# Kernel optimization log

Hardware: AMD Instinct MI355X
Metric: run time of the kernel (lower is better)

The kernel has to match this reference:

```python
"""Interleaved hybrid backbone for a diffusion / flow-matching generator over latent tokens.

Layer i uses token mixer (i mod 2): 0 = bidirectional Conformer convolution module,
1 = bidirectional multi-scale retention (RetNet, chunkwise-recurrent form). Every layer is
followed by a dense SwiGLU FFN. All sub-layers are pre-RMSNorm with adaLN modulation
(shift, scale, gate from SiLU(c) for latent tokens, SiLU(c_ctx) for context tokens) and plain
residual adds; one final RMSNorm on the latent stream.

The context sequence is an un-noised prefix of the same trunk (same weights). Context tokens
read only context tokens; latent tokens read all context tokens and all latent tokens:
  * convolution module: context and latent are two separate sequences (zero padding each);
  * retention: one context scan per direction, and each latent scan starts from its own
    direction's final context state.

Inputs:  x (BATCH, SEQ, D_MODEL), c (BATCH, D_MODEL), ctx (BATCH, CTX_LEN, D_MODEL),
         c_ctx (D_MODEL,), plus per-layer parameters stacked along a leading layer axis.
Output:  latent stream (BATCH, SEQ, D_MODEL).
"""
import jax, jax.numpy as jnp
from jax import lax

D_MODEL = 1024
BATCH = 1
SEQ = 16384
DEPTH = 4

CTX_LEN = 256
GRID_W = 64
N_MIXERS = 2
CONV_KERNEL = 31
CONV_PAD = CONV_KERNEL // 2
RET_HEADS = 4
RET_DK = D_MODEL // RET_HEADS
RET_DV = 2 * RET_DK
RET_QK_W = RET_HEADS * RET_DK
RET_V_W = RET_HEADS * RET_DV
RET_IN_W = 2 * RET_QK_W + 3 * RET_V_W
RET_CHUNK = 128
ROPE_BASE = 10000.0
D_FF = -(-8 * D_MODEL // (3 * 256)) * 256
NORM_EPS = 1e-6
LN_EPS = 1e-5


def rms_norm(x, g):
    xf = x.astype(jnp.float32)
    y = xf * lax.rsqrt(jnp.mean(jnp.square(xf), axis=-1, keepdims=True) + NORM_EPS)
    return y.astype(x.dtype) * g


def layer_norm(x, g, b):
    xf = x.astype(jnp.float32)
    mu = jnp.mean(xf, axis=-1, keepdims=True)
    var = jnp.mean(jnp.square(xf - mu), axis=-1, keepdims=True)
    return ((xf - mu) * lax.rsqrt(var + LN_EPS)).astype(x.dtype) * g + b


def swiglu(h, w_in, w_out):
    gt, up = jnp.split(h @ w_in, 2, axis=-1)
    return (jax.nn.silu(gt) * up) @ w_out


def conv_module(h, pw1_w, pw1_b, dw_w, dw_b, ln_g, ln_b, pw2_w, pw2_b):
    """Conformer convolution module on one sequence h (B, T, D)."""
    a, gt = jnp.split(h @ pw1_w + pw1_b, 2, axis=-1)
    u = a * jax.nn.sigmoid(gt)
    u = lax.conv_general_dilated(
        u, dw_w[:, None, :].astype(u.dtype), window_strides=(1,),
        padding=[(CONV_PAD, CONV_PAD)], dimension_numbers=("NWC", "WIO", "NWC"),
        feature_group_count=D_MODEL) + dw_b
    u = jax.nn.silu(layer_norm(u, ln_g, ln_b))
    return u @ pw2_w + pw2_b


def axial_rope(n_rows):
    """2D axial rotary tables (T, RET_DK): first half of dims rotates by row, second by column."""
    row = jnp.repeat(jnp.arange(n_rows, dtype=jnp.float32), GRID_W)
    col = jnp.tile(jnp.arange(GRID_W, dtype=jnp.float32), n_rows)
    quarter = RET_DK // 4
    inv = ROPE_BASE ** (-jnp.arange(quarter, dtype=jnp.float32) / quarter)
    ar = row[:, None] * inv
    ac = col[:, None] * inv
    ang = jnp.concatenate([ar, ar, ac, ac], axis=-1)
    return jnp.cos(ang), jnp.sin(ang)


def apply_rope(t, cos, sin):
    r1, r2, c1, c2 = jnp.split(t, 4, axis=-1)
    rot = jnp.concatenate([-r2, r1, -c2, c1], axis=-1)
    return t * cos[None, :, None, :].astype(t.dtype) + rot * sin[None, :, None, :].astype(t.dtype)


def retention_scan(q, k, v, gamma, state0):
    """Chunkwise-recurrent retention. q, k: (B, H, T, DK); v: (B, H, T, DV); gamma: (H,);
    state0: (B, H, DK, DV) float32. Returns outputs (B, H, T, DV) float32 and final state."""
    b, h, t, _ = q.shape
    n = t // RET_CHUNK

    def chunks(a):
        return jnp.moveaxis(a.astype(jnp.float32).reshape(b, h, n, RET_CHUNK, a.shape[-1]), 2, 0)

    log_g = jnp.log(gamma.astype(jnp.float32))
    idx = jnp.arange(RET_CHUNK, dtype=jnp.float32)
    rel = idx[:, None] - idx[None, :]
    decay_intra = jnp.where(rel >= 0, jnp.exp(jnp.maximum(rel, 0.0)[None] * log_g[:, None, None]), 0.0)
    q_decay = jnp.exp((idx + 1.0)[None, :] * log_g[:, None])
    k_decay = jnp.exp((RET_CHUNK - 1.0 - idx)[None, :] * log_g[:, None])
    chunk_decay = jnp.exp(RET_CHUNK * log_g)[:, None, None]

    def step(state, qkv):
        qc, kc, vc = qkv
        scores = jnp.einsum('bhid,bhjd->bhij', qc, kc) * decay_intra
        out = (jnp.einsum('bhij,bhjv->bhiv', scores, vc)
               + jnp.einsum('bhid,bhdv->bhiv', qc, state) * q_decay[None, :, :, None])
        state = state * chunk_decay + jnp.einsum('bhjd,bhjv->bhdv', kc * k_decay[None, :, :, None], vc)
        return state, out

    state, out = lax.scan(step, state0, (chunks(q), chunks(k), chunks(v)))
    out = jnp.moveaxis(out, 0, 2).reshape(b, h, t, -1)
    return out, state


def head_norm(y):
    y = y * lax.rsqrt(jnp.mean(jnp.square(y), axis=-1, keepdims=True) + NORM_EPS)
    b, h, t, dv = y.shape
    return y.transpose(0, 2, 1, 3).reshape(b, t, h * dv)


def retention_mixer(h_lat, h_ctx, w_in, log2_eps, w_out, cos, sin, need_ctx_out):
    """Bidirectional multi-scale retention with context prefix state carry-over."""
    gamma = 1.0 - jnp.exp2(log2_eps.astype(jnp.float32))

    def project(h, rope):
        b, t, _ = h.shape
        q, k, v, gf, gb = jnp.split(
            h @ w_in, [RET_QK_W, 2 * RET_QK_W, 2 * RET_QK_W + RET_V_W, 2 * RET_QK_W + 2 * RET_V_W], axis=-1)
        q = q.reshape(b, t, RET_HEADS, RET_DK)
        k = k.reshape(b, t, RET_HEADS, RET_DK)
        if rope:
            q = apply_rope(q, cos, sin)
            k = apply_rope(k, cos, sin)
        k = k * (RET_DK ** -0.5)
        v = v.reshape(b, t, RET_HEADS, RET_DV)
        heads = lambda a: a.transpose(0, 2, 1, 3)
        return heads(q), heads(k), heads(v), gf, gb

    flip = lambda a: jnp.flip(a, axis=2)
    q_c, k_c, v_c, gf_c, gb_c = project(h_ctx, False)
    q_l, k_l, v_l, gf_l, gb_l = project(h_lat, True)
    zero = jnp.zeros((h_lat.shape[0], RET_HEADS, RET_DK, RET_DV), jnp.float32)

    yf_c, s_f = retention_scan(q_c, k_c, v_c, gamma[0], zero)
    yb_c, s_b = retention_scan(flip(q_c), flip(k_c), flip(v_c), gamma[1], zero)
    yf_l, _ = retention_scan(q_l, k_l, v_l, gamma[0], s_f)
    yb_l, _ = retention_scan(flip(q_l), flip(k_l), flip(v_l), gamma[1], s_b)

    def merge(yf, yb, gf, gb):
        y = jax.nn.silu(gf) * head_norm(yf).astype(gf.dtype) + jax.nn.silu(gb) * head_norm(yb).astype(gb.dtype)
        return y @ w_out

    out_lat = merge(yf_l, flip(yb_l), gf_l, gb_l)
    out_ctx = merge(yf_c, flip(yb_c), gf_c, gb_c) if need_ctx_out else None
    return out_lat, out_ctx


def setup_inputs(seed: int = 0) -> dict:
    key = jax.random.key(seed)
    ks = jax.random.split(key, 24)
    n_conv = (DEPTH + N_MIXERS - 1) // N_MIXERS
    n_ret = DEPTH // N_MIXERS
    nrm = lambda k, shape, fan_in, s=1.0: jax.random.normal(k, shape, jnp.float32) * (s * fan_in ** -0.5)
    gain = lambda k, shape: 1.0 + 0.02 * jax.random.normal(k, shape, jnp.float32)
    bias = lambda k, shape: 0.02 * jax.random.normal(k, shape, jnp.float32)
    log2_eps = (-5.0 - jnp.arange(RET_HEADS, dtype=jnp.float32))[None, None, :] \
        + 0.1 * jax.random.normal(ks[17], (n_ret, 2, RET_HEADS), jnp.float32)
    return {
        "x": jax.random.normal(ks[0], (BATCH, SEQ, D_MODEL), jnp.float32),
        "c": jax.random.normal(ks[1], (BATCH, D_MODEL), jnp.float32),
        "ctx": jax.random.normal(ks[2], (BATCH, CTX_LEN, D_MODEL), jnp.float32),
        "c_ctx": jax.random.normal(ks[3], (D_MODEL,), jnp.float32),
        "mod_w": nrm(ks[4], (DEPTH, D_MODEL, 6 * D_MODEL), D_MODEL, 0.5),
        "mod_b": bias(ks[5], (DEPTH, 6 * D_MODEL)),
        "norm1_g": gain(ks[6], (DEPTH, D_MODEL)),
        "norm2_g": gain(ks[7], (DEPTH, D_MODEL)),
        "conv_pw1_w": nrm(ks[8], (n_conv, D_MODEL, 2 * D_MODEL), D_MODEL),
        "conv_pw1_b": bias(ks[9], (n_conv, 2 * D_MODEL)),
        "conv_dw_w": nrm(ks[10], (n_conv, CONV_KERNEL, D_MODEL), CONV_KERNEL),
        "conv_dw_b": bias(ks[11], (n_conv, D_MODEL)),
        "conv_ln_g": gain(ks[12], (n_conv, D_MODEL)),
        "conv_ln_b": bias(ks[13], (n_conv, D_MODEL)),
        "conv_pw2_w": nrm(ks[14], (n_conv, D_MODEL, D_MODEL), D_MODEL),
        "conv_pw2_b": bias(ks[15], (n_conv, D_MODEL)),
        "ret_w_in": nrm(ks[16], (n_ret, D_MODEL, RET_IN_W), D_MODEL),
        "ret_log2_eps": log2_eps,
        "ret_w_out": nrm(ks[18], (n_ret, RET_V_W, D_MODEL), RET_V_W),
        "ffn_w_in": nrm(ks[19], (DEPTH, D_MODEL, 2 * D_FF), D_MODEL),
        "ffn_w_out": nrm(ks[20], (DEPTH, D_FF, D_MODEL), D_FF),
        "final_norm_g": gain(ks[21], (D_MODEL,)),
    }


def reference(x, c, ctx, c_ctx, mod_w, mod_b, norm1_g, norm2_g,
              conv_pw1_w, conv_pw1_b, conv_dw_w, conv_dw_b, conv_ln_g, conv_ln_b, conv_pw2_w, conv_pw2_b,
              ret_w_in, ret_log2_eps, ret_w_out, ffn_w_in, ffn_w_out, final_norm_g):
    n_tok = x.shape[1]
    ROWS = n_tok // GRID_W
    cos, sin = axial_rope(ROWS)
    silu_c = jax.nn.silu(c)[:, None, :]
    silu_cc = jax.nn.silu(c_ctx)
    ctx_s = ctx

    for i in range(DEPTH):
        last = i == DEPTH - 1
        j = i // N_MIXERS
        m_lat = jnp.split(silu_c @ mod_w[i] + mod_b[i], 6, axis=-1)
        m_ctx = jnp.split(silu_cc @ mod_w[i] + mod_b[i], 6, axis=-1)
        h_lat = rms_norm(x, norm1_g[i]) * (1 + m_lat[1]) + m_lat[0]

        if i % N_MIXERS == 0:
            conv_args = (conv_pw1_w[j], conv_pw1_b[j], conv_dw_w[j], conv_dw_b[j],
                         conv_ln_g[j], conv_ln_b[j], conv_pw2_w[j], conv_pw2_b[j])
            y_lat = conv_module(h_lat, *conv_args)
            if not last:
                h_ctx = rms_norm(ctx_s, norm1_g[i]) * (1 + m_ctx[1]) + m_ctx[0]
                y_ctx = conv_module(h_ctx, *conv_args)
        else:
            h_ctx = rms_norm(ctx_s, norm1_g[i]) * (1 + m_ctx[1]) + m_ctx[0]
            y_lat, y_ctx = retention_mixer(h_lat, h_ctx, ret_w_in[j], ret_log2_eps[j], ret_w_out[j],
                                           cos, sin, not last)

        x = x + m_lat[2] * y_lat
        x = x + m_lat[5] * swiglu(rms_norm(x, norm2_g[i]) * (1 + m_lat[4]) + m_lat[3], ffn_w_in[i], ffn_w_out[i])
        if not last:
            ctx_s = ctx_s + m_ctx[2] * y_ctx
            ctx_s = ctx_s + m_ctx[5] * swiglu(rms_norm(ctx_s, norm2_g[i]) * (1 + m_ctx[4]) + m_ctx[3],
                                              ffn_w_in[i], ffn_w_out[i])

    return rms_norm(x, final_norm_g)
```

## Files before the change

### kernel.hip

```cpp
#include <hip/hip_runtime.h>
#include <cstdio>
#include <cstdint>
#include <utility>

#ifndef ONE_LAUNCH
#define ONE_LAUNCH 1
#endif

typedef unsigned short bf16_t;
typedef short bf16x8 __attribute__((ext_vector_type(8)));
typedef float f32x4 __attribute__((ext_vector_type(4)));
typedef float f32x2 __attribute__((ext_vector_type(2)));
typedef unsigned u32x2 __attribute__((ext_vector_type(2)));
typedef unsigned u32x4 __attribute__((ext_vector_type(4)));
typedef __bf16 bf16x2_t __attribute__((ext_vector_type(2)));
typedef short s16x4 __attribute__((ext_vector_type(4)));
#define LAS __attribute__((address_space(3)))

constexpr int D = 1024, T = 16384, TC = 256, R = T + TC, NH = 4, DK = 256, DV = 512, QKW = 1024, VW = 2048, INW = 8192, DFF = 2816, FF2 = 5632, CK = 31, DEPTH = 4;
constexpr int NSLOT = 33;
constexpr float NORM_EPS = 1e-6f, LN_EPS = 1e-5f;

constexpr size_t MiB = 1u << 20, KiB = 1u << 10;
constexpr size_t WS_CTL = 0, CTL_ZERO_BYTES = 1 * MiB;
// ... 43 lines not shown
    const int Gp = (quarter >> 1) * 4 + (idx >> 4), i = (quarter & 1) * 16 + (idx & 15);
    return part * 1024 + h * 256 + 32 * Gp + i;
}
__device__ __forceinline__ int perm_any(int mode, int n, int H) { return mode == 0 ? n : (mode == 1 ? perm_glu(n, H) : perm_win(n)); }

struct Args { const float* in[22]; float* out; unsigned char* ws; int ph_lo, ph_hi; };

struct Ctx {
    LAS unsigned char* lds;
    int tid, lane, wave, G, bid;
    const float* const* in; float* out; unsigned char* ws;
};

__device__ __forceinline__ void relane(Ctx& C) {
    int wv = C.wave; asm volatile("" : "+s"(wv)); int ln = (int)__builtin_amdgcn_mbcnt_hi(~0u, __builtin_amdgcn_mbcnt_lo(~0u, 0u)); asm volatile("" : "+v"(ln));
    int bd = C.bid, gg = C.G; asm volatile("" : "+s"(bd), "+s"(gg));
    C.wave = wv; C.lane = ln; C.tid = wv * 64 + ln; C.bid = bd; C.G = gg;
}
template <int VSILU, bool NTL = true  >
__device__ __forceinline__ void gemv2_unit(Ctx& C, const float* W, int N, int n0, const float* v0, const float* v1, const float* bias, float* o0, float* o1, int pmode, int H) {
    LAS float* red = (LAS float*)C.lds;
    const int c4 = C.tid & 15, ks = C.tid >> 4;
    f32x4 a0 = {0.f, 0.f, 0.f, 0.f}, a1 = {0.f, 0.f, 0.f, 0.f};
#pragma unroll 8
    for (int i = 0; i < 32; ++i) {
        const int k = ks * 32 + i;
        const f32x4 w = NTL ? __builtin_nontemporal_load((const f32x4*)(W + (size_t)k * N + n0 + 4 * c4)) : *(const f32x4*)(W + (size_t)k * N + n0 + 4 * c4);
        float x0 = v0[k], x1 = v1[k];
        if (VSILU) { x0 = siluf(x0); x1 = siluf(x1); }
        a0 += w * x0; a1 += w * x1;
    }
#pragma unroll
    for (int e = 0; e < 4; ++e) { red[(ks * 2 + 0) * 64 + 4 * c4 + e] = a0[e]; red[(ks * 2 + 1) * 64 + 4 * c4 + e] = a1[e]; }
    __syncthreads();
    if (C.tid < 128) {
        const int s = C.tid >> 6, col = C.tid & 63; float sum = 0.f;
#pragma unroll 8
        for (int k2 = 0; k2 < 32; ++k2) sum += red[(k2 * 2 + s) * 64 + col];
        const int n = n0 + col; if (bias) sum += bias[n];
        (s ? o1 : o0)[perm_any(pmode, n, H)] = sum;
    }
    __syncthreads();
}

struct PrepItem { const float* W; bf16_t* WT; const float* sg; const float* sm; int K, N, pmode, H, k0, n0; };
__device__ __forceinline__ bool prep_decode(Ctx& C, int i, int part, int it, PrepItem& P) {
    const int j = i >> 1; const bool conv = (i & 1) == 0;
    const int I_A = (part & 1) ? (conv ? 16 * 64 : 16 * 256) : 0, I_A2 = (part & 4) ? (conv ? 16 * 32 : 32 * 32) : 0, I_F1 = (part & 2) ? 16 * 176 : 0, I_F2 = (part & 2) ? 44 * 32 : 0;
    if (it >= I_A + I_A2 + I_F1 + I_F2) return false;
    int r = it; P.sg = nullptr; P.sm = nullptr;
    if (r < I_A) { if (conv) { P.W = C.in[8] + (size_t)j * 1024 * 2048; P.K = 1024; P.N = 2048; P.pmode = 1; P.H = 1024; } else { P.W = C.in[16] + (size_t)j * 1024 * 8192; P.K = 1024; P.N = 8192; P.pmode = 2; P.H = 0; }
                   P.WT = (bf16_t*)(C.ws + WS_WA); P.sg = C.in[6] + i * 1024; P.sm = (const float*)(C.ws + WS_MODV) + (i * 2) * 6144 + 1024; }
    else if ((r -= I_A) < I_A2) { if (conv) { P.W = C.in[14] + (size_t)j * 1024 * 1024; P.K = 1024; } else { P.W = C.in[18] + (size_t)j * 2048 * 1024; P.K = 2048; }
                   P.N = 1024; P.pmode = 0; P.H = 0; P.WT = (bf16_t*)(C.ws + WS_WA2); }
    else if ((r -= I_A2) < I_F1) { P.W = C.in[19] + (size_t)i * 1024 * FF2; P.K = 1024; P.N = FF2; P.pmode = 1; P.H = DFF; P.WT = (bf16_t*)(C.ws + WS_WF1); P.sg = C.in[7] + i * 1024; P.sm = (const float*)(C.ws + WS_MODV) + (i * 2) * 6144 + 4096; }
    else { r -= I_F1; P.W = C.in[20] + (size_t)i * DFF * 1024; P.K = DFF; P.N = 1024; P.pmode = 0; P.H = 0; P.WT = (bf16_t*)(C.ws + WS_WF2); }
    const int nblk = P.N / 32; P.k0 = 64 * (r / nblk); P.n0 = 32 * (r % nblk);
    return true;
}
__device__ __forceinline__ void prep_layer(Ctx& C, int i, int part, int cu_lo) {
    if (C.bid < cu_lo) return;
    LAS float* scr = (LAS float*)(C.lds + C.wave * 16384);
    const int gw = (C.bid - cu_lo) * 8 + C.wave, NGW = (C.G - cu_lo) * 8, lane = C.lane;
    PrepItem P, Pn; f32x4 v[8], vn[8]; float sk[8], skn[8];
    bool have = prep_decode(C, i, part, gw, P);
    if (have) {
#pragma unroll
        for (int q = 0; q < 8; ++q) { const int k = P.k0 + 8 * q + (lane >> 3); v[q] = __builtin_nontemporal_load((const f32x4*)(P.W + (size_t)k * P.N + P.n0 + 4 * (lane & 7))); sk[q] = P.sg ? P.sg[k] * (1.f + P.sm[k]) : 1.f; }
    }
    for (int it = gw; have; it += NGW) {
        const bool havn = prep_decode(C, i, part, it + NGW, Pn);
        if (havn) {
#pragma unroll
            for (int q = 0; q < 8; ++q) { const int k = Pn.k0 + 8 * q + (lane >> 3); vn[q] = __builtin_nontemporal_load((const f32x4*)(Pn.W + (size_t)k * Pn.N + Pn.n0 + 4 * (lane & 7))); skn[q] = Pn.sg ? Pn.sg[k] * (1.f + Pn.sm[k]) : 1.f; }
        }
#pragma unroll
        for (int q = 0; q < 8; ++q) { LAS float* d = scr + (8 * q + (lane >> 3)) * 33 + 4 * (lane & 7); d[0] = v[q][0] * sk[q]; d[1] = v[q][1] * sk[q]; d[2] = v[q][2] * sk[q]; d[3] = v[q][3] * sk[q]; }
        asm volatile("s_waitcnt lgkmcnt(0)" ::: "memory");
        const int c = lane & 7;
        const int rA = P.pmode ? 32 * (c >> 2) + 4 * (c & 3) : 8 * c, rB = P.pmode ? rA + 16 : rA + 4;
#pragma unroll
        for (int jj = 0; jj < 4; ++jj) { const int n = (lane >> 3) + 8 * jj; const LAS float* sp = scr + rA * 33 + n; const LAS float* sq = scr + rB * 33 + n;
            u32x4 o; o.x = pk2(sp[0 * 33], sp[1 * 33]); o.y = pk2(sp[2 * 33], sp[3 * 33]); o.z = pk2(sq[0 * 33], sq[1 * 33]); o.w = pk2(sq[2 * 33], sq[3 * 33]);
            *(u32x4*)(P.WT + (size_t)perm_any(P.pmode, P.n0 + n, P.H) * P.K + P.k0 + 8 * c) = o; }
        asm volatile("s_waitcnt lgkmcnt(0)" ::: "memory");
        P = Pn; have = havn;
#pragma unroll
        for (int q = 0; q < 8; ++q) { v[q] = vn[q]; sk[q] = skn[q]; }
    }
}

__device__ __forceinline__ float row_rs(const float* stats, int row, int fq) {
    const f32x4 p = *(const f32x4*)(stats + (size_t)row * 16 + 4 * fq);
    float s = (p[0] + p[1]) + (p[2] + p[3]);
    s += __shfl_xor(s, 16); s += __shfl_xor(s, 32);
    return __builtin_amdgcn_rsqf(s * (1.0f / 1024.0f) + NORM_EPS);
}
struct EpiGLU {
    static constexpr bool STATS = false, NEEDRS = true, PAIR2 = true, CVPRE = false;
    unsigned char* ws; int cvoff  , cvstride  , outoff  , ldo, act;
    float* stats;
    __device__ __forceinline__ float row_begin(int row, int fq) const { return row_rs((const float*)(ws + WS_STATS), row, fq); }
    __device__ __forceinline__ float item(int row, int colp, f32x4 v0, f32x4 v1, float rs) const {
        const float* cv = (const float*)ws + cvoff + (row < T ? 0 : cvstride);
        const f32x4 ca = *(const f32x4*)(cv + colp), cg = *(const f32x4*)(cv + colp + 16);
        float o[4];
#pragma unroll
        for (int e = 0; e < 4; ++e) { const float a = rs * v0[e] + ca[e], g = rs * v1[e] + cg[e]; o[e] = act == 0 ? a * sigmf(g) : siluf(a) * g; }
        const int oc = 128 * (colp >> 8) + 32 * ((colp >> 5) & 3) + 8 * ((colp >> 2) & 3) + 4 * ((colp >> 7) & 1);
        u32x2 w; w.x = pk2(o[0], o[1]); w.y = pk2(o[2], o[3]);
        *(u32x2*)((bf16_t*)(ws + outoff) + (size_t)row * ldo + oc) = w;
        return 0.f;
    }
    struct CV { f32x4 ca0, cg0, ca1, cg1; };
// ... 215 lines not shown
    PG8_WAIT_V(0);
    if constexpr (!ALIGN_EPI) { if (wr == 0) PG8_BAR; }
    PG8_BAR;
    if constexpr (Epi::AFTER_DRAIN) { E.fused(acc, cur, wr, wc, fr, fq, lds, wid, lane); S.done(cur); }
#undef PG8_SA
#undef PG8_SB
#undef PG8_STAGE
#undef PG8_LDA
#undef PG8_LDB
#undef PG8_MMA
#undef PG8_WAIT_V
#undef PG8_WAIT_L
#undef PG8_BAR
#undef PG8_SCHED
}
}

template <class E0> struct EpiAdapt {
    static constexpr bool PERM = false, AFTER_DRAIN = false;
    E0 e; int col_base;
    __device__ __forceinline__ void operator()(const pg8::f32x4 (&acc)[2][2][4][2], const pg8::Unit& u, int wr, int wc, int fr, int fq) const {
        auto cvv = [&]() { if constexpr (E0::PAIR2) return e.load_cv(u.pm * 256, col_base + u.pn * 256 + wc * 32 + 4 * fq); else return 0; }();
        auto cvw = [&]() { if constexpr (E0::CVPRE) return e.load_cvw(u.pm * 256, col_base + u.pn * 256 + wc * 32 + 4 * fq); else return 0; }();
        float rs8[2][4];
#pragma unroll
        for (int ai = 0; ai < 2; ++ai)
#pragma unroll
            for (int m = 0; m < 4; ++m) rs8[ai][m] = e.row_begin(u.pm * 256 + ai * 128 + wr * 64 + m * 16 + fr, fq);
#pragma unroll
        for (int ai = 0; ai < 2; ++ai)
#pragma unroll
            for (int m = 0; m < 4; ++m) {
                const int row = u.pm * 256 + ai * 128 + wr * 64 + m * 16 + fr;
                const float rs = rs8[ai][m];
                float ss = 0.f;
                if constexpr (E0::PAIR2) e.item2(row, col_base + u.pn * 256 + wc * 32 + 4 * fq, acc[ai][0][m][0], acc[ai][0][m][1], acc[ai][1][m][0], acc[ai][1][m][1], rs, cvv);
                else if constexpr (E0::CVPRE) {
#pragma unroll
                    for (int bj = 0; bj < 2; ++bj) ss += e.item_cv(row, col_base + u.pn * 256 + bj * 128 + wc * 32 + 4 * fq, acc[ai][bj][m][0], acc[ai][bj][m][1], rs, cvw.c[bj][0], cvw.c[bj][1]);
                } else {
#pragma unroll
                    for (int bj = 0; bj < 2; ++bj) ss += e.item(row, col_base + u.pn * 256 + bj * 128 + wc * 32 + 4 * fq, acc[ai][bj][m][0], acc[ai][bj][m][1], rs);
                }
                if constexpr (E0::STATS) { ss += __shfl_xor(ss, 16); ss += __shfl_xor(ss, 32); if (fq == 0) e.stats[(size_t)row * 16 + (col_base >> 6) + u.pn * 4 + wc] = ss; }
            }
    }
};
struct EpiResBig {
    static constexpr bool PERM = false, AFTER_DRAIN = false;
    EpiRes e; LAS unsigned char* lds; bool first  , f32out  ;
    template <bool FIRST>
// ... 33 lines not shown
        }
    }
    __device__ __forceinline__ void operator()(const pg8::f32x4 (&acc)[2][2][4][2], const pg8::Unit& u, int wr, int wc, int fr, int fq) const {
        LAS float* cvec = (LAS float*)(lds + 131072 + 2048 + (wr * 4 + wc) * 512);
        {   const int l = fq * 16 + fr, col = u.pn * 256 + 128 * (l >> 5) + wc * 32 + (l & 31);
            const float mgv = ((const float*)e.ws + e.mgoff)[col];
            float bv = 0.f; if (e.bias) bv = e.bias[col];
            cvec[l] = mgv; cvec[64 + l] = bv; }
        if (first) { half<true>(acc, u, 0, wr, wc, fr, fq, cvec); half<true>(acc, u, 1, wr, wc, fr, fq, cvec); }
        else { half<false>(acc, u, 0, wr, wc, fr, fq, cvec); half<false>(acc, u, 1, wr, wc, fr, fq, cvec); }
    }
};
struct EpiVt {
    static constexpr bool PERM = false, AFTER_DRAIN = false;
    unsigned char* ws; int cvoff;
    __device__ __forceinline__ void operator()(const pg8::f32x4 (&acc)[2][2][4][2], const pg8::Unit& u, int wr, int wc, int fr, int fq) const {
        bf16_t* vt = (bf16_t*)(ws + WS_VT);
        const float* cv = (const float*)ws + cvoff + (u.pm * 256 < T ? 0 : 8192);
        float c4[2][2];
#pragma unroll
        for (int bj = 0; bj < 2; ++bj)
#pragma unroll
            for (int n = 0; n < 2; ++n) c4[bj][n] = cv[2048 + u.pn * 256 + bj * 128 + wc * 32 + 16 * n + fr];
#pragma unroll
        for (int ai = 0; ai < 2; ++ai)
#pragma unroll
            for (int p = 0; p < 2; ++p) {
                const int rowb = u.pm * 256 + ai * 128 + wr * 64 + 32 * p;
                const float rsA = row_rs((const float*)(ws + WS_STATS), rowb + fr, fq), rsB = row_rs((const float*)(ws + WS_STATS), rowb + 16 + fr, fq);
                float rs8[8];
#pragma unroll
                for (int e = 0; e < 8; ++e) { const float ra = __shfl(rsA, (8 * fq + e) & 15), rb = __shfl(rsB, (8 * fq + e) & 15); rs8[e] = fq < 2 ? ra : rb; }
#pragma unroll
                for (int bj = 0; bj < 2; ++bj)
#pragma unroll
                    for (int n = 0; n < 2; ++n) {
                        const int col = u.pn * 256 + bj * 128 + wc * 32 + 16 * n + fr; const float c0 = c4[bj][n];
                        const pg8::f32x4 a0 = acc[ai][bj][2 * p][n], a1 = acc[ai][bj][2 * p + 1][n];
                        u32x4 w; w.x = pk2(a0[0] * rs8[0] + c0, a0[1] * rs8[1] + c0); w.y = pk2(a0[2] * rs8[2] + c0, a0[3] * rs8[3] + c0);
                        w.z = pk2(a1[0] * rs8[4] + c0, a1[1] * rs8[5] + c0); w.w = pk2(a1[2] * rs8[6] + c0, a1[3] * rs8[7] + c0);
                        *(u32x4*)(vt + (size_t)col * R + rowb + 8 * fq) = w;
                    }
            }
    }
};
template <int NT, int KS, class Epi>
__device__ __forceinline__ void sgemm_small(Ctx& C, const bf16_t* A, const bf16_t* Bt, int row_lo, int Mrows, const Epi& E, int n_lo, int n_hi) {
    constexpr int K = 256 * KS, K8 = 32 * KS;
    constexpr int PD = NT == 16 ? 2 : (NT == 8 ? (KS < 4 ? KS : 4) : (KS < 6 ? KS : 6));
    const int w = C.wave, fr = C.lane & 15, fq = C.lane >> 4;
    const int nM = Mrows / 16, nS = (n_hi - n_lo) * (16 / NT), nU = nM * nS;
    LAS f32x4* xch = (LAS f32x4*)C.lds;
// ... 49 lines not shown
    }
}
template <int NT, class E0>
__device__ __forceinline__ void gemm_both(Ctx& C, const bf16_t* A, const bf16_t* Bt, int Mbig, int N, int K, const E0& E, int ctx_n_lo, int ctx_n_hi, int nb_lo = 0, int nb_hi = -1) {
    if (nb_hi < 0) nb_hi = N / 256;
    { pg8::Gemm g{A, Bt + (size_t)nb_lo * 256 * K, Mbig, (nb_hi - nb_lo) * 256, K}; pg8::StaticOrder S; S.init(Mbig, (nb_hi - nb_lo) * 256, C.G, C.bid); EpiAdapt<E0> EA{E, nb_lo * 256};
      pg8::gemm_phase<EpiAdapt<E0>, pg8::StaticOrder, true, true>(C.lds, g, S, EA); }
    if (Mbig < R && ctx_n_hi > ctx_n_lo) { __syncthreads(); relane(C); sgemm_small<NT, 4>(C, A, Bt, T, R - T, E, ctx_n_lo, ctx_n_hi); }
}
__device__ __forceinline__ void dwconv_phase(Ctx& C, int j) {
    const bf16_t* U = (const bf16_t*)(C.ws + WS_U); bf16_t* A2 = (bf16_t*)(C.ws + WS_A2);
    const float* dww = C.in[10] + (size_t)j * CK * 1024; const float* dwb = C.in[11] + j * 1024; const float* lng = C.in[12] + j * 1024; const float* lnb = C.in[13] + j * 1024;
    constexpr int TT = 33, NR = TT + 30;
    LAS unsigned char* tile = C.lds; LAS float* part = (LAS float*)(C.lds + NR * 2048);
    const int tid = C.tid;
    constexpr int NUL = (T + TT - 1) / TT, NUC = (TC + TT - 1) / TT;
    f32x2 wt[CK];
#pragma unroll
    for (int jt = 0; jt < CK; ++jt) wt[jt] = *(const f32x2*)(dww + jt * 1024 + 2 * tid);
    const f32x2 b2 = *(const f32x2*)(dwb + 2 * tid), g2 = *(const f32x2*)(lng + 2 * tid), bb2 = *(const f32x2*)(lnb + 2 * tid);
    for (int u = C.bid; u < NUL + NUC; u += C.G) {
        const bool lat = u < NUL; const int base = lat ? 0 : T, n = lat ? T : TC, t0 = TT * (lat ? u : u - NUL);
        const int nv = (n - t0) < TT ? (n - t0) : TT;
        for (int idx = tid; idx < NR * 128; idx += 512) {
            const int rr = idx >> 7, ch = idx & 127, tt = t0 - 15 + rr;
            u32x4 v = {0u, 0u, 0u, 0u};
            if (tt >= 0 && tt < n) v = *(const u32x4*)(U + (size_t)(base + tt) * 1024 + ch * 8);
            *(LAS u32x4*)(tile + rr * 2048 + ch * 16) = v;
        }
        __syncthreads();
        f32x2 o[TT];
#pragma unroll
        for (int t = 0; t < TT; ++t) o[t] = b2;
#pragma unroll
        for (int hb = 0; hb < 3; ++hb) {
            f32x2 xw[41];
#pragma unroll
            for (int r = 0; r < 41; ++r) { const unsigned uu = *(const LAS unsigned*)(tile + (11 * hb + r) * 2048 + tid * 4); xw[r] = (f32x2){bflo(uu), bfhi(uu)}; }
#pragma unroll
            for (int t = 0; t < 11; ++t)
#pragma unroll
                for (int jt = 0; jt < CK; ++jt) o[11 * hb + t] += wt[jt] * xw[t + jt];
        }
#pragma unroll
        for (int t = 0; t < TT; ++t) {
            const float s = wave_sum63(o[t].x + o[t].y), q = wave_sum63(o[t].x * o[t].x + o[t].y * o[t].y);
            if (C.lane == 63) { part[(t * 8 + C.wave) * 2] = s; part[(t * 8 + C.wave) * 2 + 1] = q; }
        }
        __syncthreads();
#pragma unroll
        for (int t = 0; t < TT; ++t) {
// ... 133 lines not shown
    }
}

template <int MT, int PV = 0>
__device__ __forceinline__ void readout_units(Ctx& C, int j) {
    const bf16_t* Q = (const bf16_t*)(C.ws + WS_Q); const bf16_t* Kb = (const bf16_t*)(C.ws + WS_K); const bf16_t* Vt = (const bf16_t*)(C.ws + WS_VT);
    const bf16_t* Scp = (const bf16_t*)(C.ws + WS_SCP); bf16_t* GF = (bf16_t*)(C.ws + WS_GF); const bf16_t* GB = (const bf16_t*)(C.ws + WS_GB);
    constexpr int QP = 264, PP = 136;
    constexpr int NROW = 16 * MT;
    LAS bf16_t* Qs = (LAS bf16_t*)C.lds;
    LAS bf16_t* P2 = (LAS bf16_t*)(C.lds + NROW * QP * 2);
    LAS float* red = (LAS float*)(C.lds + NROW * QP * 2 + 2 * NROW * PP * 2);
    const int w = C.wave, tid = C.tid;
    const int nunits = MT == 8 ? 512 : 32;
    for (int u0 = (MT == 8 ? C.bid : C.G - 1 - C.bid); u0 < nunits; u0 += C.G) {
        int h, b, sb = 0;
        if (MT != 8) { h = u0 & 3; sb = (u0 >> 2) & 3; b = 128 + (u0 >> 4); }
        else if (C.G == 256) { const int r = u0 >> 8, x = u0 & 7, idx = (u0 & 255) >> 3, grp = r * 64 + x * 8 + (idx >> 2); h = grp & 3; b = (grp >> 2) * 4 + (idx & 3); }
        else { h = u0 & 3; b = u0 >> 2; }
        const bool lat = b < 128; const int base = lat ? 0 : T, nb = lat ? 128 : 2, bl = lat ? b : b - 128;
        const int g = bl >> 2, slot = lat ? g : 32;
        const int gend = (4 * (g + 1) < nb ? 4 * (g + 1) : nb);
        const int i0 = base + 128 * bl + NROW * sb, il0 = 128 * bl + NROW * sb;
#pragma unroll
        for (int i = 0; i < MT; ++i) { const int c = tid + 512 * i, row = c >> 5, ch = c & 31;
            *(LAS u32x4*)(Qs + row * QP + 8 * ch) = *(const u32x4*)(Q + (size_t)(i0 + row) * 1024 + h * 256 + 8 * ch); }
        __syncthreads();
#pragma unroll 1
        for (int dir = 0; dir < 2; ++dir) {
            int lane_o = C.lane; asm volatile("" : "+v"(lane_o));
            const int fr = lane_o & 15, fq = lane_o >> 4;
            const float gam = 1.0f - exp2f(C.in[17][(j * 2 + dir) * 4 + h]); const float L = log2f(gam);
            f32x4 acc[MT][4];
#pragma unroll
            for (int mt = 0; mt < MT; ++mt)
#pragma unroll
                for (int nt = 0; nt < 4; ++nt) acc[mt][nt] = (f32x4){0.f, 0.f, 0.f, 0.f};
            const int kb_lo = dir == 0 ? 4 * g : bl, kb_hi = dir == 0 ? bl : gend - 1;
            const bf16_t* sb = Scp + ((size_t)((slot * 4 + h) * 2 + dir) * 512) * 256 + (size_t)(64 * w + 16 * (fr >> 2) + (fr & 3)) * 256 + 8 * fq;
#pragma unroll 1
            for (int kq = 0; kq < (PV == 5 ? 0 : 4); ++kq) {
                bf16x8 sf[2][4];
#pragma unroll
                for (int k2 = 0; k2 < 2; ++k2)
#pragma unroll
                    for (int nt = 0; nt < 4; ++nt) sf[k2][nt] = *(const bf16x8*)(sb + (size_t)(4 * nt) * 256 + 32 * (2 * kq + k2));
#pragma unroll
                for (int k2 = 0; k2 < 2; ++k2)
#pragma unroll
// ... 138 lines not shown
    float* s1 = (float*)(C.ws + WS_S1); float* s2 = (float*)(C.ws + WS_S2);
    for (int idx = C.bid * 512 + C.tid; idx < 8192; idx += C.G * 512) {
        const int i = idx >> 11, s = (idx >> 10) & 1, k = idx & 1023;
        const float l1 = 1.f + modv[(i * 2) * 6144 + 1024 + k], l2 = 1.f + modv[(i * 2) * 6144 + 4096 + k];
        s1[idx] = s ? (l1 != 0.f ? (1.f + modv[(i * 2 + 1) * 6144 + 1024 + k]) / l1 : 0.f) : C.in[6][i * 1024 + k] * l1;
        s2[idx] = s ? (l2 != 0.f ? (1.f + modv[(i * 2 + 1) * 6144 + 4096 + k]) / l2 : 0.f) : C.in[7][i * 1024 + k] * l2;
    }
    float* cvA = (float*)(C.ws + WS_CVA); float* cvF = (float*)(C.ws + WS_CVF);
    for (int u = C.bid; u < 672; u += C.G) {
        if (u < 320) {
            int i, nbk; if (u < 32) { i = 0; nbk = u; } else if (u < 160) { i = 1; nbk = u - 32; } else if (u < 192) { i = 2; nbk = u - 160; } else { i = 3; nbk = u - 192; }
            const int j = i >> 1; const float* v0 = modv + (i * 2 + 0) * 6144; const float* v1 = modv + (i * 2 + 1) * 6144;
            if (i == 0) gemv2_unit<0, false>(C, C.in[8] + (size_t)j * 1024 * 2048, 2048, 64 * nbk, v0, v1, C.in[9] + j * 2048, cvA + (i * 2) * 8192, cvA + (i * 2 + 1) * 8192, 1, 1024);
            else if ((i & 1) == 0) gemv2_unit<0>(C, C.in[8] + (size_t)j * 1024 * 2048, 2048, 64 * nbk, v0, v1, C.in[9] + j * 2048, cvA + (i * 2) * 8192, cvA + (i * 2 + 1) * 8192, 1, 1024);
            else gemv2_unit<0>(C, C.in[16] + (size_t)j * 1024 * 8192, 8192, 64 * nbk, v0, v1, nullptr, cvA + (i * 2) * 8192, cvA + (i * 2 + 1) * 8192, 2, 0);
        } else {
            const int i = (u - 320) / 88, nbk = (u - 320) % 88;
            const float* v0 = modv + (i * 2 + 0) * 6144 + 3072; const float* v1 = modv + (i * 2 + 1) * 6144 + 3072;
            if (i == 0) gemv2_unit<0, false>(C, C.in[19] + (size_t)i * 1024 * FF2, FF2, 64 * nbk, v0, v1, nullptr, cvF + (i * 2) * FF2, cvF + (i * 2 + 1) * FF2, 1, DFF);
            else gemv2_unit<0>(C, C.in[19] + (size_t)i * 1024 * FF2, FF2, 64 * nbk, v0, v1, nullptr, cvF + (i * 2) * FF2, cvF + (i * 2 + 1) * FF2, 1, DFF);
        }
    }
    bf16_t* xs = (bf16_t*)C.out; float* stats = (float*)(C.ws + WS_STATS); float* xctx = (float*)(C.ws + WS_XCTX);
    for (int row = C.bid * 8 + C.wave; row < R; row += C.G * 8) {
        const bool lat = row < T;
        const float* src = lat ? C.in[0] + (size_t)row * 1024 : C.in[2] + (size_t)(row - T) * 1024;
        float ss = 0.f;
#pragma unroll
        for (int jj = 0; jj < 4; ++jj) {
            const int k = 4 * C.lane + 256 * jj;
            const f32x4 v = *(const f32x4*)(src + k);
            ss += (v[0] * v[0] + v[1] * v[1]) + (v[2] * v[2] + v[3] * v[3]);
            f32x4 f = {1.f, 1.f, 1.f, 1.f};
            if (!lat) { const f32x4 ml = *(const f32x4*)(modv + 1024 + k), mc = *(const f32x4*)(modv + 6144 + 1024 + k);
#pragma unroll
                for (int e = 0; e < 4; ++e) { const float l1 = 1.f + ml[e]; f[e] = l1 != 0.f ? (1.f + mc[e]) / l1 : 0.f; } }
            u32x2 w; w.x = pk2(v[0] * f[0], v[1] * f[1]); w.y = pk2(v[2] * f[2], v[3] * f[3]);
            *(u32x2*)(xs + (size_t)row * 1024 + ((k & ~31) | ((k & 12) << 1) | ((k & 16) >> 2))) = w;
        }
#pragma unroll
        for (int off = 1; off < 64; off <<= 1) ss += __shfl_xor(ss, off);
        if (C.lane < 16) stats[(size_t)row * 16 + C.lane] = C.lane == 0 ? ss : 0.f;
    }
    prep_layer(C, 0, 7, 0);
}
__device__ __forceinline__ void phase_final(Ctx& C) {
    const float* stats = (const float*)(C.ws + WS_STATS);
    for (int row = C.bid * 8 + C.wave; row < T; row += C.G * 8) {
        float s = C.lane < 16 ? stats[(size_t)row * 16 + C.lane] : 0.f;
#pragma unroll
        for (int off = 1; off < 64; off <<= 1) s += __shfl_xor(s, off);
        const float r = __builtin_amdgcn_rsqf(s * (1.f / 1024.f) + NORM_EPS);
        float* xr = C.out + (size_t)row * 1024; const float* xf = (const float*)(C.ws + WS_GF) + (size_t)row * 1024;
#pragma unroll
        for (int jj = 0; jj < 4; ++jj) { const int k = 4 * C.lane + 256 * jj; const f32x4 v = __builtin_nontemporal_load((const f32x4*)(xf + k)), g = *(const f32x4*)(C.in[21] + k); *(f32x4*)(xr + k) = v * r * g; }
    }
}

constexpr int NPHASE = 31;
template <int SK  , int RK = 0  >
__device__ __forceinline__ void run_phase(Ctx& C, int ph) {
    const int i = (ph - 2) / 7, sub = (ph - 2) % 7, j = i >> 1; const bool conv = (i & 1) == 0;
    const bool last = i == DEPTH - 1;
    float* stats = (float*)(C.ws + WS_STATS);
    const bf16_t* xs = (const bf16_t*)C.out;
    constexpr int F_MODV = (int)(WS_MODV / 4), F_S1 = (int)(WS_S1 / 4), F_S2 = (int)(WS_S2 / 4), F_CVA = (int)(WS_CVA / 4), F_CVF = (int)(WS_CVF / 4);
    if constexpr (SK == 0 || SK == 1) {
        if constexpr (SK == 0) { EpiGLU E{C.ws, F_CVA + (i * 2) * 8192, 8192, (int)WS_U, 1024, 0, stats}; gemm_both<8>(C, xs, (const bf16_t*)(C.ws + WS_WA), T, 2048, 1024, E, 0, 8); }
        else {
            EpiWin E{C.ws, F_CVA + (i * 2) * 8192, stats};
            const bf16_t* WA = (const bf16_t*)(C.ws + WS_WA);
            const bool ctx_first = ((C.bid >> 3) & 1) != 0;
            if (ctx_first) { sgemm_small<8, 4>(C, xs, WA, T, R - T, E, last ? 4 : 0, last ? 16 : 32); }
            gemm_both<8>(C, xs, WA, T, 8192, 1024, E, 0, 0, 0, 8);
            { pg8::Gemm g{xs, WA + (size_t)2048 * 1024, T, 2048, 1024}; pg8::StaticOrder S; S.init(T, 2048, C.G, C.bid); EpiVt EV{C.ws, F_CVA + (i * 2) * 8192};
              pg8::gemm_phase<EpiVt, pg8::StaticOrder, true, true, true, true>(C.lds, g, S, EV); }
            gemm_both<8>(C, xs, WA, T, 8192, 1024, E, 0, 0, 16, 32);
            if (!ctx_first) { __syncthreads(); relane(C); sgemm_small<8, 4>(C, xs, WA, T, R - T, E, last ? 4 : 0, last ? 16 : 32); }
// ... 48 lines not shown
        __builtin_amdgcn_s_sleep(1);
        if ((++sp & 255u) == 0u) { if (xb_ld(&bar[XB_TMO])) break; if (sp > XB_SPIN_CAP) { atomicAdd(&bar[XB_TMO], 1u); break; } }
    }
    nloc = mine > 0u ? mine : 1u; nx = cnt > 0u ? cnt : 1u;
}
__device__ __forceinline__ void xcd_barrier(const XcdBarrier& b) {
    asm volatile("s_waitcnt vmcnt(0)" ::: "memory");
    __syncthreads();
    if (threadIdx.x == 0) {
        unsigned* bar = b.bar;
        __builtin_amdgcn_s_waitcnt(0);
        unsigned nloc = b.st[0], nx = b.st[1];
        if (nloc == 0u) { xcd_barrier_complete(bar, b.x, nloc, nx); b.st[0] = nloc; b.st[1] = nx; }
        const unsigned old = xb_add(&bar[XB_XSUB(b.x)], 1u);
        const unsigned gen = old / nloc;
        if (old + 1u == (gen + 1u) * nloc) {
            __builtin_amdgcn_fence(__ATOMIC_RELEASE, "agent");
            asm volatile("s_waitcnt vmcnt(0)" ::: "memory");
            const unsigned og = xb_add(&bar[XB_TOP], 1u);
            __builtin_amdgcn_fence(__ATOMIC_ACQUIRE, "agent");
            const unsigned tg = og / nx;
            if (og + 1u == (tg + 1u) * nx) xb_add(&bar[XB_TOPGEN], 1u);
            else XB_SPIN(xb_ld(&bar[XB_TOPGEN]) == tg, bar);
            asm volatile("s_waitcnt vmcnt(0)" ::: "memory");
        } else {
            __builtin_amdgcn_fence(__ATOMIC_ACQUIRE, "agent");
            asm volatile("s_waitcnt vmcnt(0)" ::: "memory");
            XB_SPIN(xb_ld(&bar[XB_TOPGEN]) == gen, bar);
            asm volatile("" ::: "memory");
        }
    }
    __syncthreads();
}
constexpr int MISC_OFF = LDS_BYTES - 512;
constexpr int CW_BAR = 4096;

#ifndef PROBE_DUP
#define PROBE_DUP 0
#endif
#if ONE_LAUNCH
template <int PH> __device__ __forceinline__ void phase_body(Ctx& C) {
    constexpr int i = (PH - 2) / 7, sub = (PH - 2) % 7, j = i >> 1; constexpr bool conv = (i & 1) == 0;
    if (PH == 0) phase_p0(C);
    else if (PH == 1) phase_p1(C);
    else if (PH == 30) phase_final(C);
    else if (sub == 1) { if (i > 0) { prep_layer(C, i, 2, (!conv && C.G == 256) ? 16 : 0); __syncthreads(); } if (conv) dwconv_phase(C, j); else ugemm_phase(C, j); }
    else if (sub == 2) prefix_phase(C, j);
    else if (sub == 3) readout_phase(C, j, i == DEPTH - 1);
    else run_phase<(sub == 0 ? (conv ? 0 : 1) : (sub == 5 ? 2 : 3))>(C, PH);
}
template <int PH> __device__ __forceinline__ void one_phase(Ctx& C, const Args& args, const XcdBarrier& bar) {
// ... 134 lines not shown
```

Baseline: 2.888 ms.

## Batch global loads ahead of use and localize barrier spinning per XCD

Several loops are restructured so that all global loads are issued before any use, separated by scheduling barriers. This covers the gemv weight stream, the weight-prep transpose (now triple-buffered), the row-stats reads in epilogues, the conv tile fill, the retention Q tile, and the first and final row-normalize phases, which now handle 2 or 4 rows per wave. The goal is more memory-level parallelism and hidden load latency, paid for with extra registers that may lower occupancy. The grid barrier also changes: non-leader blocks now spin on a per-XCD generation counter bumped by the XCD leader instead of the single global counter, which cuts cross-die contention but adds one extra atomic on the barrier path.

```diff
diff --git a/kernel.hip b/kernel.hip
--- a/kernel.hip
+++ b/kernel.hip
@@ -89,13 +89,25 @@
     LAS float* red = (LAS float*)C.lds;
     const int c4 = C.tid & 15, ks = C.tid >> 4;
     f32x4 a0 = {0.f, 0.f, 0.f, 0.f}, a1 = {0.f, 0.f, 0.f, 0.f};
-#pragma unroll 8
-    for (int i = 0; i < 32; ++i) {
-        const int k = ks * 32 + i;
-        const f32x4 w = NTL ? __builtin_nontemporal_load((const f32x4*)(W + (size_t)k * N + n0 + 4 * c4)) : *(const f32x4*)(W + (size_t)k * N + n0 + 4 * c4);
-        float x0 = v0[k], x1 = v1[k];
-        if (VSILU) { x0 = siluf(x0); x1 = siluf(x1); }
-        a0 += w * x0; a1 += w * x1;
+#pragma unroll 1
+    for (int b = 0; b < 2; ++b) {
+        f32x4 w[16]; float x0[16], x1[16];
+#pragma unroll
+        for (int i = 0; i < 16; ++i) { const int k = ks * 32 + b * 16 + i; x0[i] = v0[k]; x1[i] = v1[k]; }
+        __builtin_amdgcn_sched_barrier(0);
+#pragma unroll
+        for (int i = 0; i < 16; ++i) {
+            const int k = ks * 32 + b * 16 + i;
+            w[i] = NTL ? __builtin_nontemporal_load((const f32x4*)(W + (size_t)k * N + n0 + 4 * c4)) : *(const f32x4*)(W + (size_t)k * N + n0 + 4 * c4);
+        }
+        __builtin_amdgcn_sched_barrier(0);
+#pragma unroll
+        for (int i = 0; i < 16; ++i) {
+            float y0 = x0[i], y1 = x1[i];
+            if (VSILU) { y0 = siluf(y0); y1 = siluf(y1); }
+            a0 += w[i] * y0; a1 += w[i] * y1;
+        }
+        __builtin_amdgcn_sched_barrier(0);
     }
 #pragma unroll
     for (int e = 0; e < 4; ++e) { red[(ks * 2 + 0) * 64 + 4 * c4 + e] = a0[e]; red[(ks * 2 + 1) * 64 + 4 * c4 + e] = a1[e]; }
@@ -125,38 +137,52 @@
     const int nblk = P.N / 32; P.k0 = 64 * (r / nblk); P.n0 = 32 * (r % nblk);
     return true;
 }
+#define PREP_LOAD(v_, s_, P_) { float sgv[8], smv[8]; \
+        _Pragma("unroll") for (int q = 0; q < 8; ++q) { const int k = (P_).k0 + 8 * q + (lane >> 3); sgv[q] = (P_).sg ? (P_).sg[k] : 1.f; smv[q] = (P_).sg ? (P_).sm[k] : 0.f; } \
+        __builtin_amdgcn_sched_barrier(0); \
+        _Pragma("unroll") for (int q = 0; q < 8; ++q) { const int k = (P_).k0 + 8 * q + (lane >> 3); v_[q] = __builtin_nontemporal_load((const f32x4*)((P_).W + (size_t)k * (P_).N + (P_).n0 + 4 * (lane & 7))); } \
+        __builtin_amdgcn_sched_barrier(0); \
+        _Pragma("unroll") for (int q = 0; q < 8; ++q) s_[q] = sgv[q] * (1.f + smv[q]); }
+#define PREP_PROC(v_, s_, P_) do { \
+        _Pragma("unroll") for (int q = 0; q < 8; ++q) { LAS float* d = scr + (8 * q + (lane >> 3)) * 33 + 4 * (lane & 7); d[0] = v_[q][0] * s_[q]; d[1] = v_[q][1] * s_[q]; d[2] = v_[q][2] * s_[q]; d[3] = v_[q][3] * s_[q]; } \
+        asm volatile("s_waitcnt lgkmcnt(0)" ::: "memory"); \
+          \
+        const int rA = (P_).pmode ? 32 * (c >> 2) + 4 * (c & 3) : 8 * c, rB = (P_).pmode ? rA + 16 : rA + 4; \
+        _Pragma("unroll") for (int jj = 0; jj < 4; ++jj) { const int n = (lane >> 3) + 8 * jj; const LAS float* sp = scr + rA * 33 + n; const LAS float* sq = scr + rB * 33 + n; \
+            u32x4 o; o.x = pk2(sp[0 * 33], sp[1 * 33]); o.y = pk2(sp[2 * 33], sp[3 * 33]); o.z = pk2(sq[0 * 33], sq[1 * 33]); o.w = pk2(sq[2 * 33], sq[3 * 33]); \
+            *(u32x4*)((P_).WT + (size_t)perm_any((P_).pmode, (P_).n0 + n, (P_).H) * (P_).K + (P_).k0 + 8 * c) = o; } \
+        asm volatile("s_waitcnt lgkmcnt(0)" ::: "memory"); } while (0)
 __device__ __forceinline__ void prep_layer(Ctx& C, int i, int part, int cu_lo) {
     if (C.bid < cu_lo) return;
     LAS float* scr = (LAS float*)(C.lds + C.wave * 16384);
-    const int gw = (C.bid - cu_lo) * 8 + C.wave, NGW = (C.G - cu_lo) * 8, lane = C.lane;
-    PrepItem P, Pn; f32x4 v[8], vn[8]; float sk[8], skn[8];
-    bool have = prep_decode(C, i, part, gw, P);
-    if (have) {
-#pragma unroll
-        for (int q = 0; q < 8; ++q) { const int k = P.k0 + 8 * q + (lane >> 3); v[q] = __builtin_nontemporal_load((const f32x4*)(P.W + (size_t)k * P.N + P.n0 + 4 * (lane & 7))); sk[q] = P.sg ? P.sg[k] * (1.f + P.sm[k]) : 1.f; }
-    }
-    for (int it = gw; have; it += NGW) {
-        const bool havn = prep_decode(C, i, part, it + NGW, Pn);
-        if (havn) {
-#pragma unroll
-            for (int q = 0; q < 8; ++q) { const int k = Pn.k0 + 8 * q + (lane >> 3); vn[q] = __builtin_nontemporal_load((const f32x4*)(Pn.W + (size_t)k * Pn.N + Pn.n0 + 4 * (lane & 7))); skn[q] = Pn.sg ? Pn.sg[k] * (1.f + Pn.sm[k]) : 1.f; }
-        }
-#pragma unroll
-        for (int q = 0; q < 8; ++q) { LAS float* d = scr + (8 * q + (lane >> 3)) * 33 + 4 * (lane & 7); d[0] = v[q][0] * sk[q]; d[1] = v[q][1] * sk[q]; d[2] = v[q][2] * sk[q]; d[3] = v[q][3] * sk[q]; }
-        asm volatile("s_waitcnt lgkmcnt(0)" ::: "memory");
-        const int c = lane & 7;
-        const int rA = P.pmode ? 32 * (c >> 2) + 4 * (c & 3) : 8 * c, rB = P.pmode ? rA + 16 : rA + 4;
-#pragma unroll
-        for (int jj = 0; jj < 4; ++jj) { const int n = (lane >> 3) + 8 * jj; const LAS float* sp = scr + rA * 33 + n; const LAS float* sq = scr + rB * 33 + n;
-            u32x4 o; o.x = pk2(sp[0 * 33], sp[1 * 33]); o.y = pk2(sp[2 * 33], sp[3 * 33]); o.z = pk2(sq[0 * 33], sq[1 * 33]); o.w = pk2(sq[2 * 33], sq[3 * 33]);
-            *(u32x4*)(P.WT + (size_t)perm_any(P.pmode, P.n0 + n, P.H) * P.K + P.k0 + 8 * c) = o; }
-        asm volatile("s_waitcnt lgkmcnt(0)" ::: "memory");
-        P = Pn; have = havn;
-#pragma unroll
-        for (int q = 0; q < 8; ++q) { v[q] = vn[q]; sk[q] = skn[q]; }
-    }
-}
-
+    const int gw = (C.bid - cu_lo) * 8 + C.wave, NGW = (C.G - cu_lo) * 8, lane = C.lane, c = lane & 7;
+    PrepItem PA, PB, PC; f32x4 vA[8], vB[8], vC[8]; float sA[8], sB[8], sC[8];
+    bool hA = prep_decode(C, i, part, gw, PA), hB = false, hC = false;
+    if (hA) { PREP_LOAD(vA, sA, PA) hB = prep_decode(C, i, part, gw + NGW, PB); }
+    if (hB) { PREP_LOAD(vB, sB, PB) }
+    for (int it = gw; hA; it += 3 * NGW) {
+        hC = hB && prep_decode(C, i, part, it + 2 * NGW, PC);
+        if (hC) { PREP_LOAD(vC, sC, PC) }
+        PREP_PROC(vA, sA, PA);
+        if (!hB) break;
+        hA = hC && prep_decode(C, i, part, it + 3 * NGW, PA);
+        if (hA) { PREP_LOAD(vA, sA, PA) }
+        PREP_PROC(vB, sB, PB);
+        if (!hC) break;
+        hB = hA && prep_decode(C, i, part, it + 4 * NGW, PB);
+        if (hB) { PREP_LOAD(vB, sB, PB) }
+        PREP_PROC(vC, sC, PC);
+    }
+}
+#undef PREP_LOAD
+#undef PREP_PROC
+
+__device__ __forceinline__ f32x4 row_rs_load(const float* stats, int row, int fq) { return *(const f32x4*)(stats + (size_t)row * 16 + 4 * fq); }
+__device__ __forceinline__ float row_rs_finish(f32x4 p) {
+    float s = (p[0] + p[1]) + (p[2] + p[3]);
+    s += __shfl_xor(s, 16); s += __shfl_xor(s, 32);
+    return __builtin_amdgcn_rsqf(s * (1.0f / 1024.0f) + NORM_EPS);
+}
 __device__ __forceinline__ float row_rs(const float* stats, int row, int fq) {
     const f32x4 p = *(const f32x4*)(stats + (size_t)row * 16 + 4 * fq);
     float s = (p[0] + p[1]) + (p[2] + p[3]);
@@ -418,11 +444,16 @@
     __device__ __forceinline__ void operator()(const pg8::f32x4 (&acc)[2][2][4][2], const pg8::Unit& u, int wr, int wc, int fr, int fq) const {
         auto cvv = [&]() { if constexpr (E0::PAIR2) return e.load_cv(u.pm * 256, col_base + u.pn * 256 + wc * 32 + 4 * fq); else return 0; }();
         auto cvw = [&]() { if constexpr (E0::CVPRE) return e.load_cvw(u.pm * 256, col_base + u.pn * 256 + wc * 32 + 4 * fq); else return 0; }();
-        float rs8[2][4];
+        float rs8[2][4]; f32x4 praw[2][4];
 #pragma unroll
         for (int ai = 0; ai < 2; ++ai)
 #pragma unroll
-            for (int m = 0; m < 4; ++m) rs8[ai][m] = e.row_begin(u.pm * 256 + ai * 128 + wr * 64 + m * 16 + fr, fq);
+            for (int m = 0; m < 4; ++m) praw[ai][m] = row_rs_load((const float*)(e.ws + WS_STATS), u.pm * 256 + ai * 128 + wr * 64 + m * 16 + fr, fq);
+        __builtin_amdgcn_sched_barrier(0);
+#pragma unroll
+        for (int ai = 0; ai < 2; ++ai)
+#pragma unroll
+            for (int m = 0; m < 4; ++m) rs8[ai][m] = row_rs_finish(praw[ai][m]);
 #pragma unroll
         for (int ai = 0; ai < 2; ++ai)
 #pragma unroll
@@ -502,12 +533,18 @@
         for (int bj = 0; bj < 2; ++bj)
 #pragma unroll
             for (int n = 0; n < 2; ++n) c4[bj][n] = cv[2048 + u.pn * 256 + bj * 128 + wc * 32 + 16 * n + fr];
+        float rsl[2][2][2];
+#pragma unroll
+        for (int ai = 0; ai < 2; ++ai)
+#pragma unroll
+            for (int p = 0; p < 2; ++p) { const int rowb = u.pm * 256 + ai * 128 + wr * 64 + 32 * p;
+                rsl[ai][p][0] = row_rs((const float*)(ws + WS_STATS), rowb + fr, fq); rsl[ai][p][1] = row_rs((const float*)(ws + WS_STATS), rowb + 16 + fr, fq); }
 #pragma unroll
         for (int ai = 0; ai < 2; ++ai)
 #pragma unroll
             for (int p = 0; p < 2; ++p) {
                 const int rowb = u.pm * 256 + ai * 128 + wr * 64 + 32 * p;
-                const float rsA = row_rs((const float*)(ws + WS_STATS), rowb + fr, fq), rsB = row_rs((const float*)(ws + WS_STATS), rowb + 16 + fr, fq);
+                const float rsA = rsl[ai][p][0], rsB = rsl[ai][p][1];
                 float rs8[8];
 #pragma unroll
                 for (int e = 0; e < 8; ++e) { const float ra = __shfl(rsA, (8 * fq + e) & 15), rb = __shfl(rsB, (8 * fq + e) & 15); rs8[e] = fq < 2 ? ra : rb; }
@@ -603,11 +640,17 @@
     for (int u = C.bid; u < NUL + NUC; u += C.G) {
         const bool lat = u < NUL; const int base = lat ? 0 : T, n = lat ? T : TC, t0 = TT * (lat ? u : u - NUL);
         const int nv = (n - t0) < TT ? (n - t0) : TT;
-        for (int idx = tid; idx < NR * 128; idx += 512) {
-            const int rr = idx >> 7, ch = idx & 127, tt = t0 - 15 + rr;
-            u32x4 v = {0u, 0u, 0u, 0u};
-            if (tt >= 0 && tt < n) v = *(const u32x4*)(U + (size_t)(base + tt) * 1024 + ch * 8);
-            *(LAS u32x4*)(tile + rr * 2048 + ch * 16) = v;
+        {
+            constexpr int NLD = (NR * 128 + 511) / 512;
+            u32x4 v[NLD];
+#pragma unroll
+            for (int q = 0; q < NLD; ++q) {
+                const int idx = tid + 512 * q, rr = idx >> 7, ch = idx & 127, tt = t0 - 15 + rr;
+                v[q] = (u32x4){0u, 0u, 0u, 0u};
+                if (idx < NR * 128 && tt >= 0 && tt < n) v[q] = *(const u32x4*)(U + (size_t)(base + tt) * 1024 + ch * 8);
+            }
+#pragma unroll
+            for (int q = 0; q < NLD; ++q) { const int idx = tid + 512 * q, rr = idx >> 7, ch = idx & 127; if (idx < NR * 128) *(LAS u32x4*)(tile + rr * 2048 + ch * 16) = v[q]; }
         }
         __syncthreads();
         f32x2 o[TT];
@@ -787,9 +830,13 @@
         const int g = bl >> 2, slot = lat ? g : 32;
         const int gend = (4 * (g + 1) < nb ? 4 * (g + 1) : nb);
         const int i0 = base + 128 * bl + NROW * sb, il0 = 128 * bl + NROW * sb;
-#pragma unroll
-        for (int i = 0; i < MT; ++i) { const int c = tid + 512 * i, row = c >> 5, ch = c & 31;
-            *(LAS u32x4*)(Qs + row * QP + 8 * ch) = *(const u32x4*)(Q + (size_t)(i0 + row) * 1024 + h * 256 + 8 * ch); }
+        {   u32x4 qv[MT];
+#pragma unroll
+            for (int i = 0; i < MT; ++i) { const int c = tid + 512 * i, row = c >> 5, ch = c & 31; qv[i] = *(const u32x4*)(Q + (size_t)(i0 + row) * 1024 + h * 256 + 8 * ch); }
+            __builtin_amdgcn_sched_barrier(0);
+#pragma unroll
+            for (int i = 0; i < MT; ++i) { const int c = tid + 512 * i, row = c >> 5, ch = c & 31; *(LAS u32x4*)(Qs + row * QP + 8 * ch) = qv[i]; }
+        }
         __syncthreads();
 #pragma unroll 1
         for (int dir = 0; dir < 2; ++dir) {
@@ -974,38 +1021,58 @@
         }
     }
     bf16_t* xs = (bf16_t*)C.out; float* stats = (float*)(C.ws + WS_STATS); float* xctx = (float*)(C.ws + WS_XCTX);
-    for (int row = C.bid * 8 + C.wave; row < R; row += C.G * 8) {
-        const bool lat = row < T;
-        const float* src = lat ? C.in[0] + (size_t)row * 1024 : C.in[2] + (size_t)(row - T) * 1024;
-        float ss = 0.f;
-#pragma unroll
-        for (int jj = 0; jj < 4; ++jj) {
-            const int k = 4 * C.lane + 256 * jj;
-            const f32x4 v = *(const f32x4*)(src + k);
-            ss += (v[0] * v[0] + v[1] * v[1]) + (v[2] * v[2] + v[3] * v[3]);
-            f32x4 f = {1.f, 1.f, 1.f, 1.f};
-            if (!lat) { const f32x4 ml = *(const f32x4*)(modv + 1024 + k), mc = *(const f32x4*)(modv + 6144 + 1024 + k);
-#pragma unroll
-                for (int e = 0; e < 4; ++e) { const float l1 = 1.f + ml[e]; f[e] = l1 != 0.f ? (1.f + mc[e]) / l1 : 0.f; } }
-            u32x2 w; w.x = pk2(v[0] * f[0], v[1] * f[1]); w.y = pk2(v[2] * f[2], v[3] * f[3]);
-            *(u32x2*)(xs + (size_t)row * 1024 + ((k & ~31) | ((k & 12) << 1) | ((k & 16) >> 2))) = w;
-        }
-#pragma unroll
-        for (int off = 1; off < 64; off <<= 1) ss += __shfl_xor(ss, off);
-        if (C.lane < 16) stats[(size_t)row * 16 + C.lane] = C.lane == 0 ? ss : 0.f;
+    for (int rp = C.bid * 8 + C.wave; 2 * rp < R; rp += C.G * 8) {
+        const int row = 2 * rp; const bool lat = row < T;
+        f32x4 v[2][4];
+#pragma unroll
+        for (int rr = 0; rr < 2; ++rr) {
+            const float* src = lat ? C.in[0] + (size_t)(row + rr) * 1024 : C.in[2] + (size_t)(row + rr - T) * 1024;
+#pragma unroll
+            for (int jj = 0; jj < 4; ++jj) v[rr][jj] = *(const f32x4*)(src + 4 * C.lane + 256 * jj);
+        }
+#pragma unroll
+        for (int rr = 0; rr < 2; ++rr) {
+            float ss = 0.f;
+#pragma unroll
+            for (int jj = 0; jj < 4; ++jj) {
+                const int k = 4 * C.lane + 256 * jj; const f32x4 x4 = v[rr][jj];
+                ss += (x4[0] * x4[0] + x4[1] * x4[1]) + (x4[2] * x4[2] + x4[3] * x4[3]);
+                f32x4 f = {1.f, 1.f, 1.f, 1.f};
+                if (!lat) { const f32x4 ml = *(const f32x4*)(modv + 1024 + k), mc = *(const f32x4*)(modv + 6144 + 1024 + k);
+#pragma unroll
+                    for (int e = 0; e < 4; ++e) { const float l1 = 1.f + ml[e]; f[e] = l1 != 0.f ? (1.f + mc[e]) / l1 : 0.f; } }
+                u32x2 w; w.x = pk2(x4[0] * f[0], x4[1] * f[1]); w.y = pk2(x4[2] * f[2], x4[3] * f[3]);
+                *(u32x2*)(xs + (size_t)(row + rr) * 1024 + ((k & ~31) | ((k & 12) << 1) | ((k & 16) >> 2))) = w;
+            }
+#pragma unroll
+            for (int off = 1; off < 64; off <<= 1) ss += __shfl_xor(ss, off);
+            if (C.lane < 16) stats[(size_t)(row + rr) * 16 + C.lane] = C.lane == 0 ? ss : 0.f;
+        }
     }
     prep_layer(C, 0, 7, 0);
 }
 __device__ __forceinline__ void phase_final(Ctx& C) {
     const float* stats = (const float*)(C.ws + WS_STATS);
-    for (int row = C.bid * 8 + C.wave; row < T; row += C.G * 8) {
-        float s = C.lane < 16 ? stats[(size_t)row * 16 + C.lane] : 0.f;
-#pragma unroll
-        for (int off = 1; off < 64; off <<= 1) s += __shfl_xor(s, off);
-        const float r = __builtin_amdgcn_rsqf(s * (1.f / 1024.f) + NORM_EPS);
-        float* xr = C.out + (size_t)row * 1024; const float* xf = (const float*)(C.ws + WS_GF) + (size_t)row * 1024;
-#pragma unroll
-        for (int jj = 0; jj < 4; ++jj) { const int k = 4 * C.lane + 256 * jj; const f32x4 v = __builtin_nontemporal_load((const f32x4*)(xf + k)), g = *(const f32x4*)(C.in[21] + k); *(f32x4*)(xr + k) = v * r * g; }
+    const f32x4 g4[4] = {*(const f32x4*)(C.in[21] + 4 * C.lane), *(const f32x4*)(C.in[21] + 4 * C.lane + 256), *(const f32x4*)(C.in[21] + 4 * C.lane + 512), *(const f32x4*)(C.in[21] + 4 * C.lane + 768)};
+    for (int row0 = (C.bid * 8 + C.wave) * 4; row0 < T; row0 += C.G * 32) {
+        f32x4 v[4][4]; float s[4];
+#pragma unroll
+        for (int rr = 0; rr < 4; ++rr) {
+            s[rr] = C.lane < 16 ? stats[(size_t)(row0 + rr) * 16 + C.lane] : 0.f;
+            const float* xf = (const float*)(C.ws + WS_GF) + (size_t)(row0 + rr) * 1024;
+#pragma unroll
+            for (int jj = 0; jj < 4; ++jj) v[rr][jj] = __builtin_nontemporal_load((const f32x4*)(xf + 4 * C.lane + 256 * jj));
+        }
+#pragma unroll
+        for (int rr = 0; rr < 4; ++rr) {
+            float t = s[rr];
+#pragma unroll
+            for (int off = 1; off < 64; off <<= 1) t += __shfl_xor(t, off);
+            const float r = __builtin_amdgcn_rsqf(t * (1.f / 1024.f) + NORM_EPS);
+            float* xr = C.out + (size_t)(row0 + rr) * 1024;
+#pragma unroll
+            for (int jj = 0; jj < 4; ++jj) *(f32x4*)(xr + 4 * C.lane + 256 * jj) = v[rr][jj] * r * g4[jj];
+        }
     }
 }
 
@@ -1100,11 +1167,12 @@
             const unsigned tg = og / nx;
             if (og + 1u == (tg + 1u) * nx) xb_add(&bar[XB_TOPGEN], 1u);
             else XB_SPIN(xb_ld(&bar[XB_TOPGEN]) == tg, bar);
+            xb_add(&bar[XB_XGEN(b.x)], 1u);
             asm volatile("s_waitcnt vmcnt(0)" ::: "memory");
         } else {
             __builtin_amdgcn_fence(__ATOMIC_ACQUIRE, "agent");
             asm volatile("s_waitcnt vmcnt(0)" ::: "memory");
-            XB_SPIN(xb_ld(&bar[XB_TOPGEN]) == gen, bar);
+            XB_SPIN(xb_ld(&bar[XB_XGEN(b.x)]) == gen, bar);
             asm volatile("" ::: "memory");
         }
     }
```

Result: no change. 2.850 ms (median of 2 runs) (-1.3%).
